# Kernel tuning notes

Hardware: AMD Instinct MI355X
Metric: run time of the kernel (lower is better)

Reference implementation:

```python
"""Hybrid interleaved decoder trunk: layer i uses token mixer (i mod 3) -- RG-LRU recurrence, chunked causal spatial-gating MLP, or short gated convolution -- and every layer is followed by a squared-ReLU MLP. Pre-RMSNorm, plain residual adds, final RMSNorm.

Input  x: (BATCH, SEQ, D_MODEL) float32
Output  : (BATCH, SEQ, D_MODEL)
"""
import jax, jax.numpy as jnp
from jax import lax

D_MODEL = 1024
BATCH = 2
SEQ = 8192
DEPTH = 4

N_MIXERS = 3
N_A = (DEPTH + 2) // 3
N_B = (DEPTH + 1) // 3
N_C = DEPTH // 3
D_RNN = 1280
A_HEADS = 16
A_HEAD_DIM = D_RNN // A_HEADS
A_CONV = 4
LRU_C = 8.0
D_SGU = D_MODEL
SGU_CHUNK = 128
SGU_GROUPS = 8
SGU_GROUP_DIM = D_SGU // SGU_GROUPS
D_CONV = D_MODEL
C_CONV = 3
D_FF = 4 * D_MODEL
EPS = 1e-6


def _rmsnorm(x, g):
    x32 = x.astype(jnp.float32)
    y = x32 * lax.rsqrt(jnp.mean(x32 * x32, axis=-1, keepdims=True) + EPS)
    return y.astype(x.dtype) * g


def _causal_dwconv(x, w):
    k = w.shape[0]
    return lax.conv_general_dilated(
        x, w[:, None, :].astype(x.dtype), window_strides=(1,),
        padding=[(k - 1, 0)], dimension_numbers=("NWC", "WIO", "NWC"),
        feature_group_count=x.shape[-1])


def _lru_combine(left, right):
    a_l, b_l = left
    a_r, b_r = right
    return a_l * a_r, a_r * b_l + b_r


def _rglru_mixer(h, w_in, conv_w, conv_b, gate_a_w, gate_a_b, gate_x_w, gate_x_b, lam, w_out):
    b, s, _ = h.shape
    gate, xr = jnp.split(h @ w_in, 2, axis=-1)
    gate = jax.nn.gelu(gate)
    xr = _causal_dwconv(xr, conv_w) + conv_b
    xh = xr.reshape(b, s, A_HEADS, A_HEAD_DIM)
    r = jax.nn.sigmoid(jnp.einsum("bshi,hij->bshj", xh, gate_a_w).reshape(b, s, D_RNN) + gate_a_b)
    ig = jax.nn.sigmoid(jnp.einsum("bshi,hij->bshj", xh, gate_x_w).reshape(b, s, D_RNN) + gate_x_b)
    log_a = -LRU_C * r.astype(jnp.float32) * jax.nn.softplus(-lam.astype(jnp.float32))
    a = jnp.exp(log_a)
    u = jnp.sqrt(-jnp.expm1(2.0 * log_a)) * (ig * xr).astype(jnp.float32)
    _, hs = lax.associative_scan(_lru_combine, (a, u), axis=1)
    return (hs.astype(h.dtype) * gate) @ w_out


def _sgu_mixer(h, w_in, norm_g, w_s, s_bias, w_out):
    b, s, _ = h.shape
    z = jax.nn.gelu(h @ w_in)
    u, v = jnp.split(z, 2, axis=-1)
    v = _rmsnorm(v, norm_g)
    n_chunks = s // SGU_CHUNK
    v = v.reshape(b, n_chunks, SGU_CHUNK, SGU_GROUPS, SGU_GROUP_DIM)
    causal = jnp.tril(jnp.ones((SGU_CHUNK, SGU_CHUNK), dtype=bool))
    w_causal = jnp.where(causal[None], w_s, jnp.zeros((), w_s.dtype))
    mixed = jnp.einsum("gts,bnsgc->bntgc", w_causal, v) + s_bias.T[None, None, :, :, None]
    y = u * mixed.reshape(b, s, D_SGU)
    return y @ w_out


def _shortconv_mixer(h, w_in, conv_w, w_out):
    gb, gc, xv = jnp.split(h @ w_in, 3, axis=-1)
    y = gb * _causal_dwconv(gc * xv, conv_w)
    return y @ w_out


def _sqrelu_mlp(h, w1, w2):
    return jnp.square(jax.nn.relu(h @ w1)) @ w2


def setup_inputs(seed: int = 0) -> dict:
    key = jax.random.key(seed)
    ks = jax.random.split(key, 24)
    f32 = jnp.float32

    def w(k, shape, fan_in):
        return jax.random.normal(k, shape, f32) * (fan_in ** -0.5)

    def gain(k, shape):
        return 1.0 + 0.1 * jax.random.normal(k, shape, f32)

    def bias(k, shape, scale=0.1):
        return scale * jax.random.normal(k, shape, f32)

    a_c = jax.random.uniform(ks[11], (N_A, D_RNN), f32, minval=0.9, maxval=0.999)
    a0 = a_c ** (1.0 / LRU_C)
    a_lambda = jnp.log(a0) - jnp.log1p(-a0)

    return {
        "x": jax.random.normal(ks[0], (BATCH, SEQ, D_MODEL), f32),
        "norm_mix_g": gain(ks[1], (DEPTH, D_MODEL)),
        "norm_mlp_g": gain(ks[2], (DEPTH, D_MODEL)),
        "final_norm_g": gain(ks[3], (D_MODEL,)),
        "a_w_in": w(ks[4], (N_A, D_MODEL, 2 * D_RNN), D_MODEL),
        "a_conv_w": w(ks[5], (N_A, A_CONV, D_RNN), A_CONV),
        "a_conv_b": bias(ks[6], (N_A, D_RNN)),
        "a_gate_a_w": w(ks[7], (N_A, A_HEADS, A_HEAD_DIM, A_HEAD_DIM), A_HEAD_DIM),
        "a_gate_a_b": bias(ks[8], (N_A, D_RNN)),
        "a_gate_x_w": w(ks[9], (N_A, A_HEADS, A_HEAD_DIM, A_HEAD_DIM), A_HEAD_DIM),
        "a_gate_x_b": bias(ks[10], (N_A, D_RNN)),
        "a_lambda": a_lambda,
        "a_w_out": w(ks[12], (N_A, D_RNN, D_MODEL), D_RNN),
        "b_w_in": w(ks[13], (N_B, D_MODEL, 2 * D_SGU), D_MODEL),
        "b_norm_g": gain(ks[14], (N_B, D_SGU)),
        "b_w_s": w(ks[15], (N_B, SGU_GROUPS, SGU_CHUNK, SGU_CHUNK), SGU_CHUNK),
        "b_s_bias": gain(ks[16], (N_B, SGU_GROUPS, SGU_CHUNK)),
        "b_w_out": w(ks[17], (N_B, D_SGU, D_MODEL), D_SGU),
        "c_w_in": w(ks[18], (N_C, D_MODEL, 3 * D_CONV), D_MODEL),
        "c_conv_w": w(ks[19], (N_C, C_CONV, D_CONV), C_CONV),
        "c_w_out": w(ks[20], (N_C, D_CONV, D_MODEL), D_CONV),
        "mlp_w1": w(ks[21], (DEPTH, D_MODEL, D_FF), D_MODEL),
        "mlp_w2": w(ks[22], (DEPTH, D_FF, D_MODEL), D_FF),
    }


def reference(x, norm_mix_g, norm_mlp_g, final_norm_g,
              a_w_in, a_conv_w, a_conv_b, a_gate_a_w, a_gate_a_b, a_gate_x_w, a_gate_x_b, a_lambda, a_w_out,
              b_w_in, b_norm_g, b_w_s, b_s_bias, b_w_out,
              c_w_in, c_conv_w, c_w_out,
              mlp_w1, mlp_w2):
    for i in range(DEPTH):
        kind, j = i % N_MIXERS, i // N_MIXERS
        h = _rmsnorm(x, norm_mix_g[i])
        if kind == 0:
            mix = _rglru_mixer(h, a_w_in[j], a_conv_w[j], a_conv_b[j], a_gate_a_w[j], a_gate_a_b[j],
                               a_gate_x_w[j], a_gate_x_b[j], a_lambda[j], a_w_out[j])
        elif kind == 1:
            mix = _sgu_mixer(h, b_w_in[j], b_norm_g[j], b_w_s[j], b_s_bias[j], b_w_out[j])
        else:
            mix = _shortconv_mixer(h, c_w_in[j], c_conv_w[j], c_w_out[j])
        x = x + mix
        x = x + _sqrelu_mlp(_rmsnorm(x, norm_mlp_g[i]), mlp_w1[i], mlp_w2[i])
    return _rmsnorm(x, final_norm_g)
```

## Files before the change

kernel.hip:

```cpp
#include <hip/hip_runtime.h>
#include <hip/hip_cooperative_groups.h>
#include <cstdio>
#include <cstdint>
namespace cg = cooperative_groups;

#ifndef PHMASK
#define PHMASK 0xFFFFFFFFu
#endif
#ifndef REP_0
#define REP_0 1
#endif
#ifndef REP_1
#define REP_1 1
#endif
#ifndef REP_2
#define REP_2 1
#endif
#ifndef REP_3
#define REP_3 1
#endif
#ifndef REP_4
#define REP_4 1
#endif
#ifndef REP_5
#define REP_5 1
#endif
#ifndef REP_6
#define REP_6 1
#endif
#ifndef REP_7
#define REP_7 1
#endif
#ifndef REP_8
#define REP_8 1
#endif
#ifndef REP_9
#define REP_9 1
#endif
#ifndef REP_10
#define REP_10 1
#endif
#ifndef REP_11
#define REP_11 1
#endif
#ifndef REP_12
#define REP_12 1
#endif
#ifndef MK_MULTI
#define MK_MULTI 0
#endif

#define LAS __attribute__((address_space(3)))
typedef unsigned short bf16_t;
typedef short bf16x8 __attribute__((ext_vector_type(8)));
typedef float f32x4 __attribute__((ext_vector_type(4)));
typedef float f32x2 __attribute__((ext_vector_type(2)));
typedef unsigned u32x4 __attribute__((ext_vector_type(4)));
typedef unsigned u32x2 __attribute__((ext_vector_type(2)));

constexpr int SEQ = 8192, M = 2 * SEQ, D = 1024, DR = 1280, FF = 4096, NH = 16, HD = 80;
constexpr float EPS = 1e-6f, LOG2E = 1.4426950408889634f;
constexpr int NPHASE = 26;

constexpr size_t MiB = 1u << 20;
constexpr size_t WS_SSP = 0;
constexpr size_t WS_GW = 1 * MiB;
constexpr size_t WS_BAR = 1 * MiB + 983040;
constexpr size_t WS_WSB = 2 * MiB;
constexpr size_t WS_W = 2 * MiB + 256 * 1024;
constexpr size_t W_AWIN = WS_W, W_AWOUT = WS_W + 10 * MiB, W_BWIN = WS_W + 15 * MiB, W_BWOUT = WS_W + 19 * MiB, W_CWIN = WS_W + 21 * MiB,
                 W_CWOUT = WS_W + 27 * MiB, W_W1 = WS_W + 29 * MiB, W_W2 = WS_W + 61 * MiB;
constexpr size_t WS_XB = WS_W + 93 * MiB;
constexpr size_t WS_BIG = WS_XB + 32 * MiB;
constexpr size_t WS_END = WS_BIG + 128 * MiB;
constexpr size_t A_G = 0, A_XR = 40 * MiB, A_Y = 80 * MiB, A_AGG = 120 * MiB, A_CARRY = 124 * MiB;
constexpr size_t B_U = 0, B_V = 32 * MiB, B_Y = 64 * MiB, B_SSV = 96 * MiB;
constexpr size_t C_GCX = 0, C_Y = 96 * MiB;

constexpr int LDS_BYTES = 147456;

namespace pg8 {
constexpr int BM = 256, BK = 64, HALF = 128, HTB = HALF * BK * 2, STAGE_BYTES = 8 * HTB, NXCD = 8, WGM = 8;
__host__ __device__ __forceinline__ int lds_byte(int r, int c) { const int st = (r >> 4) * 2 + (c >> 5), rr = r & 15, cc = c & 31, ob = rr * 64 + cc * 2; return st * 1024 + (ob ^ (((ob >> 9) & 1) << 5)); }
__host__ __device__ __forceinline__ void stage_rc(int b, int& R, int& C) { const int st = b / 1024, sb = b % 1024, swz = sb ^ (((sb >> 9) & 1) << 5); R = (st >> 1) * 16 + swz / 64; C = (st & 1) * 32 + (swz % 64) / 2; }
__host__ __device__ __forceinline__ int perm32(int rho) { const int n = rho >> 4, i = rho & 15; return 8 * (i >> 2) + 4 * n + (i & 3); }

struct Unit { int pm, pn; };
struct Gemm { const bf16_t* A; const bf16_t* Bt; int M, N, K; };

struct StaticOrder {
    int nM, nN, nwg, G, c;
    __host__ __device__ void init(int M_, int N_, int G_, int c_) { nM = M_ / BM; nN = N_ / BM; nwg = nM * nN; G = G_; c = c_; }
    __host__ __device__ bool next(int i, Unit& u) const {
        const long L = (long)i * G + c; if (L >= nwg) return false;
        int wgid = (int)L; { const int q = nwg / NXCD, r = nwg % NXCD, xcd = wgid % NXCD, off = wgid / NXCD; wgid = (xcd < r ? xcd * (q + 1) : r * (q + 1) + (xcd - r) * q) + off; }
        const int nig = WGM * nN, gid = wgid / nig, fm = gid * WGM, gsz = (nM - fm) < WGM ? (nM - fm) : WGM;
        u.pm = fm + ((wgid % nig) % gsz); u.pn = (wgid % nig) / gsz; return true;
    }
};

__device__ __forceinline__ unsigned cvt_pk_bf16(float lo, float hi) { unsigned r; asm volatile("v_cvt_pk_bf16_f32 %0, %1, %2" : "=v"(r) : "v"(lo), "v"(hi)); return r; }
__device__ __forceinline__ float fast_rcp(float x) { return __builtin_amdgcn_rcpf(x); }
__device__ __forceinline__ float fast_exp2(float x) { return __builtin_amdgcn_exp2f(x); }
__device__ __forceinline__ float sigmoidf_(float z) { return fast_rcp(1.0f + fast_exp2(-LOG2E * z)); }
__device__ __forceinline__ float gelu_tanh(float x) { const float z = x * (1.0f + 0.044715f * x * x); return x * fast_rcp(1.0f + fast_exp2(-2.0f * 0.7978845608028654f * LOG2E * z)); }

__device__ __forceinline__ float row_rs(const float* ssp, int row, int fq) {
    const f32x4 p = *(const f32x4*)(ssp + (size_t)row * 16 + 4 * fq);
    float s = (p[0] + p[1]) + (p[2] + p[3]);
    s += __shfl_xor(s, 16); s += __shfl_xor(s, 32);
    return __builtin_amdgcn_rsqf(s * (1.0f / 1024.0f) + EPS);
}

template <int MODE> struct EpiAct {
    static constexpr bool PERM = true, AFTER_DRAIN = false;
// ... 142 lines not shown
#undef PG8_MMA
#undef PG8_WAIT_V
#undef PG8_WAIT_L
#undef PG8_BAR
#undef PG8_SCHED
}
}
using pg8::cvt_pk_bf16;

__device__ __forceinline__ float bf_lo(unsigned w) { return __uint_as_float(w << 16); }
__device__ __forceinline__ float bf_hi(unsigned w) { return __uint_as_float(w & 0xffff0000u); }
__device__ __forceinline__ float wave_sum(float v) {
#pragma unroll
    for (int o = 1; o < 64; o <<= 1) v += __shfl_xor(v, o);
    return v;
}
#define LDS_WAIT() asm volatile("s_waitcnt lgkmcnt(0)" ::: "memory")

struct Args { const float* in[23]; float* out; unsigned char* ws; int lo, hi; };

struct P0Item { const float* W; const float* gain; bf16_t* WT; int K, N, k0, n0; };
__device__ __forceinline__ P0Item p0_decode(const Args& a, unsigned char* ws, int it) {
    P0Item d; d.gain = nullptr; int r = it;
    if (r < 2560)        { const int j = r / 1280; r -= j * 1280; d.W = a.in[4] + (size_t)j * D * 2 * DR; d.gain = a.in[1] + (size_t)(3 * j) * D; d.WT = (bf16_t*)(ws + W_AWIN) + (size_t)j * D * 2 * DR; d.K = D; d.N = 2 * DR; }
    else if (r < 3840)   { r -= 2560; const int j = r / 640; r -= j * 640; d.W = a.in[12] + (size_t)j * DR * D; d.WT = (bf16_t*)(ws + W_AWOUT) + (size_t)j * DR * D; d.K = DR; d.N = D; }
    else if (r < 4864)   { r -= 3840; d.W = a.in[13]; d.gain = a.in[1] + 1 * D; d.WT = (bf16_t*)(ws + W_BWIN); d.K = D; d.N = 2 * D; }
    else if (r < 5376)   { r -= 4864; d.W = a.in[17]; d.WT = (bf16_t*)(ws + W_BWOUT); d.K = D; d.N = D; }
    else if (r < 6912)   { r -= 5376; d.W = a.in[18]; d.gain = a.in[1] + 2 * D; d.WT = (bf16_t*)(ws + W_CWIN); d.K = D; d.N = 3 * D; }
    else if (r < 7424)   { r -= 6912; d.W = a.in[20]; d.WT = (bf16_t*)(ws + W_CWOUT); d.K = D; d.N = D; }
    else if (r < 15616)  { r -= 7424; const int i = r >> 11; r &= 2047; d.W = a.in[21] + (size_t)i * D * FF; d.gain = a.in[2] + (size_t)i * D; d.WT = (bf16_t*)(ws + W_W1) + (size_t)i * D * FF; d.K = D; d.N = FF; }
    else                 { r -= 15616; const int i = r >> 11; r &= 2047; d.W = a.in[22] + (size_t)i * FF * D; d.WT = (bf16_t*)(ws + W_W2) + (size_t)i * FF * D; d.K = FF; d.N = D; }
    const int nblk = d.N / 32; d.k0 = 64 * (r / nblk); d.n0 = 32 * (r % nblk);
    return d;
}
constexpr int P0_NITEMS = 23808;
__device__ __forceinline__ void p0_load(const P0Item& d, int lane, f32x4 (&R)[8]) {
    const float* p = d.W + (size_t)(d.k0 + (lane >> 3)) * d.N + d.n0 + 4 * (lane & 7);
#pragma unroll
    for (int i = 0; i < 8; ++i) R[i] = __builtin_nontemporal_load((const f32x4*)(p + (size_t)(8 * i) * d.N));
}
__device__ __forceinline__ void p0_store(const P0Item& d, int lane, const f32x4 (&R)[8], LAS float* scr) {
#pragma unroll
    for (int i = 0; i < 8; ++i) { const int kk = 8 * i + (lane >> 3); const float gk = d.gain ? d.gain[d.k0 + kk] : 1.0f; LAS float* s = scr + kk * 33 + 4 * (lane & 7);
        s[0] = R[i][0] * gk; s[1] = R[i][1] * gk; s[2] = R[i][2] * gk; s[3] = R[i][3] * gk; }
    LDS_WAIT(); asm volatile("" ::: "memory");
    const int c = lane & 7;
#pragma unroll
    for (int j = 0; j < 4; ++j) { const int n = (lane >> 3) + 8 * j; const LAS float* s = scr + (8 * c) * 33 + n;
        u32x4 o; o.x = cvt_pk_bf16(s[0 * 33], s[1 * 33]); o.y = cvt_pk_bf16(s[2 * 33], s[3 * 33]); o.z = cvt_pk_bf16(s[4 * 33], s[5 * 33]); o.w = cvt_pk_bf16(s[6 * 33], s[7 * 33]);
        *(u32x4*)(d.WT + (size_t)(d.n0 + n) * d.K + d.k0 + 8 * c) = o; }
    LDS_WAIT(); asm volatile("" ::: "memory");
}

template <bool PASS2>
__device__ __forceinline__ void a_unit(int u, int lane, const bf16_t* XR, const bf16_t* G, bf16_t* Y, float* AGG, const float* CARRY,
                                       const float* conv_w, const float* conv_b, const bf16_t* GW, const float* ga_b, const float* gx_b, const float* lam) {
    const int h = u & 15, cn = u >> 4, row0 = cn * 64;
    const bool first = (cn & 127) == 0;
    const int m = lane & 15, q = lane >> 4;
    const int tl = 16 * (m >> 2) + (m & 3);
    bf16x8 Af[4][3];
#pragma unroll
    for (int ks = 0; ks < 3; ++ks) {
        const int kc0 = 32 * ks + 8 * q; const bool kval = kc0 < HD;
        f32x4 w[4][2], bb[2];
#pragma unroll
        for (int k = 0; k < 4; ++k) { w[k][0] = (f32x4){0.f, 0.f, 0.f, 0.f}; w[k][1] = w[k][0]; }
        bb[0] = (f32x4){0.f, 0.f, 0.f, 0.f}; bb[1] = bb[0];
        if (kval) {
#pragma unroll
            for (int k = 0; k < 4; ++k) { const float* p = conv_w + k * DR + HD * h + kc0; w[k][0] = *(const f32x4*)p; w[k][1] = *(const f32x4*)(p + 4); }
            bb[0] = *(const f32x4*)(conv_b + HD * h + kc0); bb[1] = *(const f32x4*)(conv_b + HD * h + kc0 + 4);
        }
#pragma unroll
        for (int rt = 0; rt < 4; ++rt) {
            f32x4 a0 = bb[0], a1 = bb[1];
#pragma unroll
            for (int k = 0; k < 4; ++k) {
                const int t = tl + 4 * rt - 3 + k;
                u32x4 xv = (u32x4){0u, 0u, 0u, 0u};
                if (kval && !(first && t < 0)) xv = *(const u32x4*)(XR + (long)(row0 + t) * DR + HD * h + kc0);
                a0[0] += w[k][0][0] * bf_lo(xv.x); a0[1] += w[k][0][1] * bf_hi(xv.x); a0[2] += w[k][0][2] * bf_lo(xv.y); a0[3] += w[k][0][3] * bf_hi(xv.y);
                a1[0] += w[k][1][0] * bf_lo(xv.z); a1[1] += w[k][1][1] * bf_hi(xv.z); a1[2] += w[k][1][2] * bf_lo(xv.w); a1[3] += w[k][1][3] * bf_hi(xv.w);
            }
            u32x4 pk; pk.x = cvt_pk_bf16(a0[0], a0[1]); pk.y = cvt_pk_bf16(a0[2], a0[3]); pk.z = cvt_pk_bf16(a1[0], a1[1]); pk.w = cvt_pk_bf16(a1[2], a1[3]);
            Af[rt][ks] = __builtin_bit_cast(bf16x8, pk);
        }
    }
#pragma unroll 1
    for (int nt = 0; nt < 5; ++nt) {
        const int c = HD * h + 16 * nt + m;
        bf16x8 Ba[3], Bx[3];
#pragma unroll
        for (int ks = 0; ks < 3; ++ks) {
            Ba[ks] = *(const bf16x8*)(GW + ((size_t)((h * 2 + 0) * HD + 16 * nt + m)) * 96 + 32 * ks + 8 * q);
            Bx[ks] = *(const bf16x8*)(GW + ((size_t)((h * 2 + 1) * HD + 16 * nt + m)) * 96 + 32 * ks + 8 * q);
        }
        bf16x8 Iq;
#pragma unroll
        for (int j = 0; j < 8; ++j) Iq[j] = (8 * q + j == 16 * (nt & 1) + m) ? (short)0x3F80 : (short)0;
        f32x4 ar[4], ax[4], ac[4];
#pragma unroll
        for (int rt = 0; rt < 4; ++rt) {
            ar[rt] = (f32x4){0.f, 0.f, 0.f, 0.f}; ax[rt] = ar[rt]; ac[rt] = ar[rt];
#pragma unroll
            for (int ks = 0; ks < 3; ++ks) {
                ar[rt] = __builtin_amdgcn_mfma_f32_16x16x32_bf16(Af[rt][ks], Ba[ks], ar[rt], 0, 0, 0);
                ax[rt] = __builtin_amdgcn_mfma_f32_16x16x32_bf16(Af[rt][ks], Bx[ks], ax[rt], 0, 0, 0);
            }
            const bf16x8 Asel = (nt < 2) ? Af[rt][0] : ((nt < 4) ? Af[rt][1] : Af[rt][2]);
            ac[rt] = __builtin_amdgcn_mfma_f32_16x16x32_bf16(Asel, Iq, ac[rt], 0, 0, 0);
        }
        const float ba = ga_b[c], bx = gx_b[c];
        const float kc = -8.0f * log1pf(__expf(-lam[c])) * LOG2E;
        float hl = 0.f, ca = 1.f; float hs[16], cs[16];
#pragma unroll
        for (int rt = 0; rt < 4; ++rt)
#pragma unroll
            for (int i = 0; i < 4; ++i) {
                const float r = pg8::sigmoidf_(ar[rt][i] + ba), ig = pg8::sigmoidf_(ax[rt][i] + bx);
                const float a = pg8::fast_exp2(r * kc);
                const float mult = __builtin_amdgcn_sqrtf(fmaxf(1.0f - a * a, 0.f));
                const float uu = mult * ig * ac[rt][i];
                hl = a * hl + uu; ca *= a;
                if (PASS2) { hs[4 * rt + i] = hl; cs[4 * rt + i] = ca; }
            }
        const float A0 = __shfl(ca, m), H0 = __shfl(hl, m), A1 = __shfl(ca, m + 16), H1 = __shfl(hl, m + 16), A2 = __shfl(ca, m + 32), H2 = __shfl(hl, m + 32);
        if (!PASS2) {
            const float A3 = __shfl(ca, m + 48), H3 = __shfl(hl, m + 48);
            float s = H0; s = A1 * s + H1; s = A2 * s + H2; s = A3 * s + H3;
            const float P = (A0 * A1) * (A2 * A3);
            if (q == 0) *(f32x2*)(AGG + ((size_t)cn * DR + c) * 2) = (f32x2){P, s};
        } else {
            const float s0 = CARRY[(size_t)cn * DR + c];
            const float s1 = A0 * s0 + H0, s2 = A1 * s1 + H1, s3 = A2 * s2 + H2;
            const float sq = q == 0 ? s0 : (q == 1 ? s1 : (q == 2 ? s2 : s3));
#pragma unroll
            for (int st = 0; st < 16; ++st) {
                const size_t off = (size_t)(row0 + 16 * q + st) * DR + c;
                const float hv = hs[st] + cs[st] * sq;
                const float gv = __uint_as_float((unsigned)G[off] << 16);
                Y[off] = (bf16_t)(cvt_pk_bf16(hv * gv, 0.f) & 0xffffu);
            }
        }
    }
}

constexpr int LDV = 136;
__device__ __forceinline__ void sgu_unit(LAS unsigned char* lds, int u, int tid, int lane, int wave, const bf16_t* U, const bf16_t* V, bf16_t* Y,
                                         const float* ssv, const float* ng, const bf16_t* WSb, const float* sbias) {
    const int g = u & 7, cn = u >> 3, row0 = cn * 128;
    LAS bf16_t* vt = (LAS bf16_t*)lds;
    {
        const int c0 = 8 * (tid & 15);
        const f32x4 g0 = *(const f32x4*)(ng + g * 128 + c0), g1 = *(const f32x4*)(ng + g * 128 + c0 + 4);
#pragma unroll
        for (int i = 0; i < 2; ++i) {
            const int s = 2 * ((tid >> 4) + 32 * i);
            const u32x4 va = *(const u32x4*)(V + (size_t)(row0 + s) * D + g * 128 + c0), vb = *(const u32x4*)(V + (size_t)(row0 + s + 1) * D + g * 128 + c0);
            float sa = 0.f, sb = 0.f;
#pragma unroll
            for (int k = 0; k < 4; ++k) { const f32x4 pa = *(const f32x4*)(ssv + (size_t)(row0 + s) * 16 + 4 * k), pb = *(const f32x4*)(ssv + (size_t)(row0 + s + 1) * 16 + 4 * k);
                sa += (pa[0] + pa[1]) + (pa[2] + pa[3]); sb += (pb[0] + pb[1]) + (pb[2] + pb[3]); }
            const float ra = __builtin_amdgcn_rsqf(sa * (1.0f / 1024.0f) + EPS), rb = __builtin_amdgcn_rsqf(sb * (1.0f / 1024.0f) + EPS);
            LAS unsigned* dst = (LAS unsigned*)(vt + s);
            dst[(c0 + 0) * (LDV / 2)] = cvt_pk_bf16(bf_lo(va.x) * ra * g0[0], bf_lo(vb.x) * rb * g0[0]);
            dst[(c0 + 1) * (LDV / 2)] = cvt_pk_bf16(bf_hi(va.x) * ra * g0[1], bf_hi(vb.x) * rb * g0[1]);
            dst[(c0 + 2) * (LDV / 2)] = cvt_pk_bf16(bf_lo(va.y) * ra * g0[2], bf_lo(vb.y) * rb * g0[2]);
            dst[(c0 + 3) * (LDV / 2)] = cvt_pk_bf16(bf_hi(va.y) * ra * g0[3], bf_hi(vb.y) * rb * g0[3]);
            dst[(c0 + 4) * (LDV / 2)] = cvt_pk_bf16(bf_lo(va.z) * ra * g1[0], bf_lo(vb.z) * rb * g1[0]);
            dst[(c0 + 5) * (LDV / 2)] = cvt_pk_bf16(bf_hi(va.z) * ra * g1[1], bf_hi(vb.z) * rb * g1[1]);
            dst[(c0 + 6) * (LDV / 2)] = cvt_pk_bf16(bf_lo(va.w) * ra * g1[2], bf_lo(vb.w) * rb * g1[2]);
            dst[(c0 + 7) * (LDV / 2)] = cvt_pk_bf16(bf_hi(va.w) * ra * g1[3], bf_hi(vb.w) * rb * g1[3]);
        }
    }
    __syncthreads();
    {
        const int m = lane & 15, q = lane >> 4, t = 16 * wave + m, kmax = wave >> 1;
        bf16x8 Bw[4];
#pragma unroll
        for (int ks = 0; ks < 4; ++ks) { Bw[ks] = (bf16x8){0, 0, 0, 0, 0, 0, 0, 0}; if (ks <= kmax) Bw[ks] = *(const bf16x8*)(WSb + ((size_t)(g * 128 + t)) * 128 + 32 * ks + 8 * q); }
        const float bias = sbias[g * 128 + t];
#pragma unroll
        for (int p = 0; p < 4; ++p) {
            f32x4 ac[2];
#pragma unroll
            for (int e = 0; e < 2; ++e) {
                ac[e] = (f32x4){0.f, 0.f, 0.f, 0.f};
                const int cc = 32 * p + 8 * (m >> 2) + 4 * e + (m & 3);
#pragma unroll
                for (int ks = 0; ks < 4; ++ks) if (ks <= kmax) {
                    const bf16x8 Afr = *(const LAS bf16x8*)(vt + cc * LDV + 32 * ks + 8 * q);
                    ac[e] = __builtin_amdgcn_mfma_f32_16x16x32_bf16(Afr, Bw[ks], ac[e], 0, 0, 0);
                }
            }
            const size_t off = (size_t)(row0 + t) * D + g * 128 + 32 * p + 8 * q;
            const u32x4 uv = *(const u32x4*)(U + off);
            u32x4 o;
// ... 33 lines not shown
    for (;;) {
        sum = 0u; cnt = 0u; mine = 0u;
#pragma unroll
        for (unsigned j = 0; j < 16; ++j) { const unsigned c = xb_ld(&bar[XB_XCNT(j)]); sum += c; cnt += (c > 0u) ? 1u : 0u; mine = (j == x) ? c : mine; }
        if (sum == G) break;
        __builtin_amdgcn_s_sleep(1);
        if ((++sp & 255u) == 0u) { if (xb_ld(&bar[XB_TMO])) break; if (sp > XB_SPIN_CAP) { atomicAdd(&bar[XB_TMO], 1u); break; } }
    }
    nloc = mine > 0u ? mine : 1u; nx = cnt > 0u ? cnt : 1u;
}
__device__ __forceinline__ void xcd_barrier(const XcdBarrier& b) {
    asm volatile("s_waitcnt vmcnt(0)" ::: "memory");
    __syncthreads();
    if (threadIdx.x == 0) {
        unsigned* bar = b.bar;
        __builtin_amdgcn_s_waitcnt(0);
        unsigned nloc = b.st[0], nx = b.st[1];
        if (nloc == 0u) { xcd_barrier_complete(bar, b.x, nloc, nx); b.st[0] = nloc; b.st[1] = nx; }
        const unsigned old = xb_add(&bar[XB_XSUB(b.x)], 1u);
        const unsigned gen = old / nloc;
        if (old + 1u == (gen + 1u) * nloc) {
            __builtin_amdgcn_fence(__ATOMIC_RELEASE, "agent");
            asm volatile("s_waitcnt vmcnt(0)" ::: "memory");
            const unsigned og = xb_add(&bar[XB_TOP], 1u);
            const unsigned tg = og / nx;
            if (og + 1u == (tg + 1u) * nx) xb_add(&bar[XB_TOPGEN], 1u);
            else XB_SPIN(xb_ld(&bar[XB_TOPGEN]) == tg, bar);
            __builtin_amdgcn_fence(__ATOMIC_ACQUIRE, "agent");
            xb_add(&bar[XB_XGEN(b.x)], 1u);
            asm volatile("s_waitcnt vmcnt(0)" ::: "memory");
        } else {
            XB_SPIN(xb_ld(&bar[XB_XGEN(b.x)]) == gen, bar);
            __builtin_amdgcn_fence(__ATOMIC_ACQUIRE, "agent");
            asm volatile("s_waitcnt vmcnt(0)" ::: "memory");
        }
    }
    __syncthreads();
}

__global__ void __launch_bounds__(512, 2) trunk_fwd(Args args) {
    extern __shared__ __attribute__((aligned(16))) unsigned char lds_raw[];
    LAS unsigned char* lds = (LAS unsigned char*)lds_raw;
    const int G_ = gridDim.x, bx = blockIdx.x;
    const int NGW = G_ * 8, NGT = G_ * 512;
#define PHASE_IDS() int tid = threadIdx.x; asm volatile("" : "+v"(tid)); const int lane = tid & 63, wave = __builtin_amdgcn_readfirstlane(tid >> 6), gw = bx * 8 + wave, gtid = bx * 512 + tid; (void)lane; (void)wave; (void)gw; (void)gtid
    unsigned char* ws = args.ws;
    float* X = args.out;
    float* SSP = (float*)(ws + WS_SSP);
    bf16_t* XB = (bf16_t*)(ws + WS_XB);
    unsigned char* BIG = ws + WS_BIG;
    const int lo = args.lo, hi = args.hi;
    int ph = 0;
#define RUN() (ph >= lo && ph < hi)
    volatile LAS unsigned* bst = (volatile LAS unsigned*)(lds + 131072);
    if (threadIdx.x < 2) bst[threadIdx.x] = 0u;
    __syncthreads();
    XcdBarrier xbar; xbar.bar = (unsigned*)(ws + WS_BAR); xbar.x = 0; xbar.st = bst;
#define SEAM() do { ++ph; if (ph > lo && ph < hi) { if (ph == 1) { cg::this_grid().sync(); xbar = xcd_barrier_post((unsigned*)(ws + WS_BAR), bst); } else xcd_barrier(xbar); } } while (0)

    _Pragma("unroll 1") for (int rep_ = 0; rep_ < (RUN() ? REP_0 : 0); ++rep_) { PHASE_IDS();
        if (bx == 0) for (int i = tid; i < XCD_BAR_WORDS; i += 512) ((unsigned*)(ws + WS_BAR))[i] = 0u;
        LAS float* scr = (LAS float*)(lds + wave * 16384);
        {
            f32x4 R0[8], R1[8];
            int it = gw;
            if (it < P0_NITEMS) { const P0Item d = p0_decode(args, ws, it); p0_load(d, lane, R0); }
#pragma unroll 1
            for (; it < P0_NITEMS; it += 2 * NGW) {
                const int it1 = it + NGW, it2 = it + 2 * NGW;
                if (it1 < P0_NITEMS) { const P0Item d1 = p0_decode(args, ws, it1); p0_load(d1, lane, R1); }
                { const P0Item d = p0_decode(args, ws, it); p0_store(d, lane, R0, scr); }
                if (it2 < P0_NITEMS) { const P0Item d2 = p0_decode(args, ws, it2); p0_load(d2, lane, R0); }
                if (it1 < P0_NITEMS) { const P0Item d1 = p0_decode(args, ws, it1); p0_store(d1, lane, R1, scr); }
            }
        }
        for (int id = gtid; id < 2 * NH * 2 * HD * 12; id += NGT) {
            const int k8 = id % 12, n = (id / 12) % HD, qq = (id / (12 * HD)) & 1, jh = id / (12 * HD * 2);
            const float* Wg = (qq ? args.in[9] : args.in[7]) + (size_t)jh * HD * HD;
            float v[8];
#pragma unroll
            for (int j = 0; j < 8; ++j) { const int k = 8 * k8 + j; v[j] = (k < HD) ? Wg[k * HD + n] : 0.f; }
            u32x4 o; o.x = cvt_pk_bf16(v[0], v[1]); o.y = cvt_pk_bf16(v[2], v[3]); o.z = cvt_pk_bf16(v[4], v[5]); o.w = cvt_pk_bf16(v[6], v[7]);
            *(u32x4*)((bf16_t*)(ws + WS_GW) + (size_t)id * 8) = o;
        }
        for (int id = gtid; id < 8 * 128 * 16; id += NGT) {
            const int s8 = id & 15, t = (id >> 4) & 127;
            const float* p = args.in[15] + (size_t)id * 8; float v[8];
#pragma unroll
            for (int j = 0; j < 8; ++j) v[j] = (8 * s8 + j <= t) ? p[j] : 0.f;
            u32x4 o; o.x = cvt_pk_bf16(v[0], v[1]); o.y = cvt_pk_bf16(v[2], v[3]); o.z = cvt_pk_bf16(v[4], v[5]); o.w = cvt_pk_bf16(v[6], v[7]);
            *(u32x4*)((bf16_t*)(ws + WS_WSB) + (size_t)id * 8) = o;
        }
        const float* x = args.in[0];
        for (int r = gw; r < M; r += 2 * NGW) {
            const int r1 = r + NGW;
            f32x4 va[4], vb[4];
#pragma unroll
            for (int j = 0; j < 4; ++j) { va[j] = __builtin_nontemporal_load((const f32x4*)(x + (size_t)r * D) + lane + 64 * j); vb[j] = (r1 < M) ? __builtin_nontemporal_load((const f32x4*)(x + (size_t)r1 * D) + lane + 64 * j) : (f32x4){0.f, 0.f, 0.f, 0.f}; }
            float sa = 0.f, sb = 0.f;
            unsigned long long* oa = (unsigned long long*)(XB + (size_t)r * D) + lane; unsigned long long* ob = (unsigned long long*)(XB + (size_t)r1 * D) + lane;
#pragma unroll
            for (int j = 0; j < 4; ++j) {
                sa += (va[j][0] * va[j][0] + va[j][1] * va[j][1]) + (va[j][2] * va[j][2] + va[j][3] * va[j][3]);
                sb += (vb[j][0] * vb[j][0] + vb[j][1] * vb[j][1]) + (vb[j][2] * vb[j][2] + vb[j][3] * vb[j][3]);
                oa[64 * j] = (unsigned long long)cvt_pk_bf16(va[j][0], va[j][1]) | ((unsigned long long)cvt_pk_bf16(va[j][2], va[j][3]) << 32);
                if (r1 < M) ob[64 * j] = (unsigned long long)cvt_pk_bf16(vb[j][0], vb[j][1]) | ((unsigned long long)cvt_pk_bf16(vb[j][2], vb[j][3]) << 32);
            }
            sa = wave_sum(sa); sb = wave_sum(sb);
            if (lane < 16) { SSP[(size_t)r * 16 + lane] = (lane == 0) ? sa : 0.f; if (r1 < M) SSP[(size_t)r1 * 16 + lane] = (lane == 0) ? sb : 0.f; }
        }
    }
    SEAM();

#pragma unroll 1
    for (int L = 0; L < 4; ++L) {
        const int kind = L % 3, j = L / 3;
        const float* xbase = (L == 0) ? args.in[0] : X;
        const bf16_t* Ymix; const bf16_t* Wout; int Kout;
        if (kind == 0) {
            bf16_t* Gb = (bf16_t*)(BIG + A_G); bf16_t* XRb = (bf16_t*)(BIG + A_XR); bf16_t* Yb = (bf16_t*)(BIG + A_Y);
            float* AGG = (float*)(BIG + A_AGG); float* CARRY = (float*)(BIG + A_CARRY);
            _Pragma("unroll 1") for (int rep_ = 0; rep_ < (RUN() ? REP_1 : 0); ++rep_) { PHASE_IDS();
                pg8::Gemm g{XB, (const bf16_t*)(ws + W_AWIN) + (size_t)j * D * 2 * DR, M, 2 * DR, D}; pg8::StaticOrder S; S.init(M, 2 * DR, G_, bx);
                pg8::EpiAct<0> E{Gb, DR, DR, (size_t)(A_XR - A_G) / 2, SSP, nullptr};
                pg8::gemm_phase<pg8::EpiAct<0>, pg8::StaticOrder>(lds, g, S, E);
            }
            SEAM();
            const float* cw = args.in[5] + (size_t)j * 4 * DR; const float* cb = args.in[6] + (size_t)j * DR;
            const bf16_t* GWl = (const bf16_t*)(ws + WS_GW) + (size_t)j * NH * 2 * HD * 96;
            const float* gab = args.in[8] + (size_t)j * DR; const float* gxb = args.in[10] + (size_t)j * DR; const float* lam = args.in[11] + (size_t)j * DR;
            _Pragma("unroll 1") for (int rep_ = 0; rep_ < (RUN() ? REP_2 : 0); ++rep_) { PHASE_IDS();
#pragma unroll 1
                for (int u = gw; u < 256 * NH; u += NGW) a_unit<false>(u, lane, XRb, Gb, Yb, AGG, CARRY, cw, cb, GWl, gab, gxb, lam);
            }
            SEAM();
            _Pragma("unroll 1") for (int rep_ = 0; rep_ < (RUN() ? REP_3 : 0); ++rep_) { PHASE_IDS();
                if (gtid < 2 * DR) {
                    const int b = gtid / DR, c = gtid % DR; float s = 0.f;
#pragma unroll 1
                    for (int n0 = 0; n0 < 128; n0 += 16) {
                        f32x2 pv[16];
#pragma unroll
                        for (int i = 0; i < 16; ++i) pv[i] = *(const f32x2*)(AGG + ((size_t)(b * 128 + n0 + i) * DR + c) * 2);
#pragma unroll
                        for (int i = 0; i < 16; ++i) { CARRY[(size_t)(b * 128 + n0 + i) * DR + c] = s; s = pv[i][0] * s + pv[i][1]; }
                    }
                }
            }
            SEAM();
            _Pragma("unroll 1") for (int rep_ = 0; rep_ < (RUN() ? REP_4 : 0); ++rep_) { PHASE_IDS();
#pragma unroll 1
                for (int u = gw; u < 256 * NH; u += NGW) a_unit<true>(u, lane, XRb, Gb, Yb, AGG, CARRY, cw, cb, GWl, gab, gxb, lam);
            }
            SEAM();
            Ymix = Yb; Wout = (const bf16_t*)(ws + W_AWOUT) + (size_t)j * DR * D; Kout = DR;
        } else if (kind == 1) {
            bf16_t* Ub = (bf16_t*)(BIG + B_U); bf16_t* Vb = (bf16_t*)(BIG + B_V); bf16_t* Yb = (bf16_t*)(BIG + B_Y); float* SSV = (float*)(BIG + B_SSV);
            _Pragma("unroll 1") for (int rep_ = 0; rep_ < (RUN() ? REP_5 : 0); ++rep_) { PHASE_IDS();
                pg8::Gemm g{XB, (const bf16_t*)(ws + W_BWIN), M, 2 * D, D}; pg8::StaticOrder S; S.init(M, 2 * D, G_, bx);
                pg8::EpiAct<2> E{Ub, D, D, (size_t)(B_V - B_U) / 2, SSP, SSV};
                pg8::gemm_phase<pg8::EpiAct<2>, pg8::StaticOrder>(lds, g, S, E);
            }
            SEAM();
            _Pragma("unroll 1") for (int rep_ = 0; rep_ < (RUN() ? REP_6 : 0); ++rep_) { PHASE_IDS();
#pragma unroll 1
                for (int u = bx; u < 128 * 8; u += G_) sgu_unit(lds, u, tid, lane, wave, Ub, Vb, Yb, SSV, args.in[14], (const bf16_t*)(ws + WS_WSB), args.in[16]);
            }
            SEAM();
            Ymix = Yb; Wout = (const bf16_t*)(ws + W_BWOUT); Kout = D;
        } else {
            bf16_t* GCX = (bf16_t*)(BIG + C_GCX); bf16_t* Yb = (bf16_t*)(BIG + C_Y);
            _Pragma("unroll 1") for (int rep_ = 0; rep_ < (RUN() ? REP_7 : 0); ++rep_) { PHASE_IDS();
                pg8::Gemm g{XB, (const bf16_t*)(ws + W_CWIN), M, 3 * D, D}; pg8::StaticOrder S; S.init(M, 3 * D, G_, bx);
                pg8::EpiAct<3> E{GCX, 3 * D, 0, 0, SSP, nullptr};
                pg8::gemm_phase<pg8::EpiAct<3>, pg8::StaticOrder>(lds, g, S, E);
            }
            SEAM();
            _Pragma("unroll 1") for (int rep_ = 0; rep_ < (RUN() ? REP_8 : 0); ++rep_) { PHASE_IDS();
                const float* cw = args.in[19];
                for (int id = gtid; id < (M / 16) * 128; id += NGT) {
                    const int cgp = id & 127, r = id >> 7, c0 = 8 * cgp, rowb = r * 16;
                    f32x4 w[3][2];
#pragma unroll
                    for (int k = 0; k < 3; ++k) { w[k][0] = *(const f32x4*)(cw + k * D + c0); w[k][1] = *(const f32x4*)(cw + k * D + c0 + 4); }
                    float p2[8], p1[8];
#pragma unroll
                    for (int jj = 0; jj < 8; ++jj) { p2[jj] = 0.f; p1[jj] = 0.f; }
                    if ((rowb & (SEQ - 1)) != 0) {
                        const u32x4 ga = *(const u32x4*)(GCX + (size_t)(rowb - 2) * 3 * D + D + c0), xa = *(const u32x4*)(GCX + (size_t)(rowb - 2) * 3 * D + 2 * D + c0);
                        const u32x4 gb_ = *(const u32x4*)(GCX + (size_t)(rowb - 1) * 3 * D + D + c0), xb_ = *(const u32x4*)(GCX + (size_t)(rowb - 1) * 3 * D + 2 * D + c0);
                        p2[0] = bf_lo(ga.x) * bf_lo(xa.x); p2[1] = bf_hi(ga.x) * bf_hi(xa.x); p2[2] = bf_lo(ga.y) * bf_lo(xa.y); p2[3] = bf_hi(ga.y) * bf_hi(xa.y);
                        p2[4] = bf_lo(ga.z) * bf_lo(xa.z); p2[5] = bf_hi(ga.z) * bf_hi(xa.z); p2[6] = bf_lo(ga.w) * bf_lo(xa.w); p2[7] = bf_hi(ga.w) * bf_hi(xa.w);
                        p1[0] = bf_lo(gb_.x) * bf_lo(xb_.x); p1[1] = bf_hi(gb_.x) * bf_hi(xb_.x); p1[2] = bf_lo(gb_.y) * bf_lo(xb_.y); p1[3] = bf_hi(gb_.y) * bf_hi(xb_.y);
                        p1[4] = bf_lo(gb_.z) * bf_lo(xb_.z); p1[5] = bf_hi(gb_.z) * bf_hi(xb_.z); p1[6] = bf_lo(gb_.w) * bf_lo(xb_.w); p1[7] = bf_hi(gb_.w) * bf_hi(xb_.w);
                    }
#pragma unroll 4
                    for (int t = 0; t < 16; ++t) {
                        const size_t ro = (size_t)(rowb + t) * 3 * D + c0;
                        const u32x4 bb = *(const u32x4*)(GCX + ro), gc = *(const u32x4*)(GCX + ro + D), xv = *(const u32x4*)(GCX + ro + 2 * D);
                        float p0[8], gbv[8];
                        p0[0] = bf_lo(gc.x) * bf_lo(xv.x); p0[1] = bf_hi(gc.x) * bf_hi(xv.x); p0[2] = bf_lo(gc.y) * bf_lo(xv.y); p0[3] = bf_hi(gc.y) * bf_hi(xv.y);
                        p0[4] = bf_lo(gc.z) * bf_lo(xv.z); p0[5] = bf_hi(gc.z) * bf_hi(xv.z); p0[6] = bf_lo(gc.w) * bf_lo(xv.w); p0[7] = bf_hi(gc.w) * bf_hi(xv.w);
                        gbv[0] = bf_lo(bb.x); gbv[1] = bf_hi(bb.x); gbv[2] = bf_lo(bb.y); gbv[3] = bf_hi(bb.y); gbv[4] = bf_lo(bb.z); gbv[5] = bf_hi(bb.z); gbv[6] = bf_lo(bb.w); gbv[7] = bf_hi(bb.w);
                        float y[8];
#pragma unroll
// ... 69 lines not shown
```

Measured before the change: 2.163 ms.

## Restructure RG-LRU scan into block units with LDS staging and fused carry computation

Replaces the per-wave RG-LRU chunk units with per-block units that stage gate weights, per-channel constants and input rows in LDS. Output rows go out as coalesced 16-byte stores through LDS instead of scalar bf16 writes. The separate carry-propagation phase and its grid barrier are removed: each block in the second pass recomputes its own carry from the chunk aggregates using a segmented in-LDS reduction. This cuts two phases and uncoalesced global traffic, at the cost of redundant aggregate reads and more LDS use, which now extends past 131072 bytes.

```diff
diff --git a/kernel.hip b/kernel.hip
--- a/kernel.hip
+++ b/kernel.hip
@@ -60,7 +60,7 @@
 
 constexpr int SEQ = 8192, M = 2 * SEQ, D = 1024, DR = 1280, FF = 4096, NH = 16, HD = 80;
 constexpr float EPS = 1e-6f, LOG2E = 1.4426950408889634f;
-constexpr int NPHASE = 26;
+constexpr int NPHASE = 24;
 
 constexpr size_t MiB = 1u << 20;
 constexpr size_t WS_SSP = 0;
@@ -309,98 +309,163 @@
     LDS_WAIT(); asm volatile("" ::: "memory");
 }
 
+namespace amid {
+constexpr int GWS = 104;
+constexpr int OFF_GW = 0, OFF_CONST = 160 * GWS * 2  , OFF_CARRY = OFF_CONST + 8 * 80 * 4, OFF_SEG = OFF_CARRY + 16 * 80 * 4, OFF_WAVE = 45056, WAVE_BYTES = 10880;
+static_assert(OFF_SEG + 6 * 80 * 2 * 4 <= OFF_WAVE && OFF_WAVE + 8 * WAVE_BYTES <= 131072 + 1024, "amid LDS map");
+}
 template <bool PASS2>
-__device__ __forceinline__ void a_unit(int u, int lane, const bf16_t* XR, const bf16_t* G, bf16_t* Y, float* AGG, const float* CARRY,
-                                       const float* conv_w, const float* conv_b, const bf16_t* GW, const float* ga_b, const float* gx_b, const float* lam) {
-    const int h = u & 15, cn = u >> 4, row0 = cn * 64;
-    const bool first = (cn & 127) == 0;
+__device__ __forceinline__ void a_block(LAS unsigned char* lds, int bu, int tid, int lane, int wave, const bf16_t* XR, const bf16_t* G, bf16_t* Y, float* AGG,
+                                        const float* conv_w, const float* conv_b, const bf16_t* GW, const float* ga_b, const float* gx_b, const float* lam) {
+    using namespace amid;
+    const int h = bu & 15, gI = bu >> 4;
+    LAS float* CST = (LAS float*)(lds + OFF_CONST);
+    LAS float* CAR = (LAS float*)(lds + OFF_CARRY);
+    for (int i = tid; i < 160 * 12; i += 512) { const int row = i / 12, ch = i % 12;
+        *(LAS u32x4*)(lds + OFF_GW + row * (GWS * 2) + ch * 16) = *(const u32x4*)(GW + ((size_t)(h * 160 + row)) * 96 + ch * 8); }
+    if (tid < 80) { const int c = HD * h + tid;
+        CST[0 * 80 + tid] = ga_b[c]; CST[1 * 80 + tid] = gx_b[c]; CST[2 * 80 + tid] = -8.0f * log1pf(__expf(-lam[c])) * LOG2E;
+        CST[3 * 80 + tid] = conv_w[0 * DR + c]; CST[4 * 80 + tid] = conv_w[1 * DR + c]; CST[5 * 80 + tid] = conv_w[2 * DR + c]; CST[6 * 80 + tid] = conv_w[3 * DR + c]; CST[7 * 80 + tid] = conv_b[c]; }
+    if (PASS2) {
+        const int cf = 16 * gI, cb0 = cf & ~127, nprev = cf - cb0, Ls = (nprev + 5) / 6;
+        LAS float* SEG = (LAS float*)(lds + OFF_SEG);
+        if (tid < 480) {
+            const int c = tid % 80, sg = tid / 80, st0 = cb0 + sg * Ls, en = (st0 + Ls < cf) ? st0 + Ls : cf;
+            f32x2 pv[19];
+#pragma unroll
+            for (int i = 0; i < 19; ++i) { const int idx = st0 + i; pv[i] = (idx < en) ? *(const f32x2*)(AGG + ((size_t)idx * DR + HD * h + c) * 2) : (f32x2){1.f, 0.f}; }
+            float P = 1.f, H = 0.f;
+#pragma unroll
+            for (int i = 0; i < 19; ++i) { H = pv[i][0] * H + pv[i][1]; P *= pv[i][0]; }
+            SEG[(sg * 80 + c) * 2] = P; SEG[(sg * 80 + c) * 2 + 1] = H;
+        }
+        __syncthreads();
+        if (tid < 80) {
+            f32x2 pv[16];
+#pragma unroll
+            for (int i = 0; i < 16; ++i) pv[i] = *(const f32x2*)(AGG + ((size_t)(cf + i) * DR + HD * h + tid) * 2);
+            float s = 0.f;
+#pragma unroll
+            for (int sg = 0; sg < 6; ++sg) s = SEG[(sg * 80 + tid) * 2] * s + SEG[(sg * 80 + tid) * 2 + 1];
+#pragma unroll
+            for (int i = 0; i < 16; ++i) { CAR[i * 80 + tid] = s; s = pv[i][0] * s + pv[i][1]; }
+        }
+    }
+    __syncthreads();
+    LAS unsigned char* Rb = lds + OFF_WAVE + wave * WAVE_BYTES;
     const int m = lane & 15, q = lane >> 4;
     const int tl = 16 * (m >> 2) + (m & 3);
-    bf16x8 Af[4][3];
-#pragma unroll
-    for (int ks = 0; ks < 3; ++ks) {
-        const int kc0 = 32 * ks + 8 * q; const bool kval = kc0 < HD;
-        f32x4 w[4][2], bb[2];
-#pragma unroll
-        for (int k = 0; k < 4; ++k) { w[k][0] = (f32x4){0.f, 0.f, 0.f, 0.f}; w[k][1] = w[k][0]; }
-        bb[0] = (f32x4){0.f, 0.f, 0.f, 0.f}; bb[1] = bb[0];
-        if (kval) {
-#pragma unroll
-            for (int k = 0; k < 4; ++k) { const float* p = conv_w + k * DR + HD * h + kc0; w[k][0] = *(const f32x4*)p; w[k][1] = *(const f32x4*)(p + 4); }
-            bb[0] = *(const f32x4*)(conv_b + HD * h + kc0); bb[1] = *(const f32x4*)(conv_b + HD * h + kc0 + 4);
-        }
-#pragma unroll
-        for (int rt = 0; rt < 4; ++rt) {
-            f32x4 a0 = bb[0], a1 = bb[1];
-#pragma unroll
-            for (int k = 0; k < 4; ++k) {
-                const int t = tl + 4 * rt - 3 + k;
-                u32x4 xv = (u32x4){0u, 0u, 0u, 0u};
-                if (kval && !(first && t < 0)) xv = *(const u32x4*)(XR + (long)(row0 + t) * DR + HD * h + kc0);
-                a0[0] += w[k][0][0] * bf_lo(xv.x); a0[1] += w[k][0][1] * bf_hi(xv.x); a0[2] += w[k][0][2] * bf_lo(xv.y); a0[3] += w[k][0][3] * bf_hi(xv.y);
-                a1[0] += w[k][1][0] * bf_lo(xv.z); a1[1] += w[k][1][1] * bf_hi(xv.z); a1[2] += w[k][1][2] * bf_lo(xv.w); a1[3] += w[k][1][3] * bf_hi(xv.w);
-            }
-            u32x4 pk; pk.x = cvt_pk_bf16(a0[0], a0[1]); pk.y = cvt_pk_bf16(a0[2], a0[3]); pk.z = cvt_pk_bf16(a1[0], a1[1]); pk.w = cvt_pk_bf16(a1[2], a1[3]);
-            Af[rt][ks] = __builtin_bit_cast(bf16x8, pk);
-        }
-    }
 #pragma unroll 1
-    for (int nt = 0; nt < 5; ++nt) {
-        const int c = HD * h + 16 * nt + m;
-        bf16x8 Ba[3], Bx[3];
+    for (int it = 0; it < 2; ++it) {
+        const int cn = 16 * gI + 8 * it + wave, row0 = cn * 64;
+        const bool first = (cn & 127) == 0;
+        int ln = lane; asm volatile("" : "+v"(ln));
+        u32x4 xr[11];
+#pragma unroll
+        for (int i = 0; i < 11; ++i) { const int id = ln + 64 * i, r = id / 10, ch = id - r * 10;
+            xr[i] = (u32x4){0u, 0u, 0u, 0u};
+            if (id < 670 && !(first && r < 3)) xr[i] = *(const u32x4*)(XR + (long)(row0 - 3 + r) * DR + HD * h + 8 * ch); }
+#pragma unroll
+        for (int i = 0; i < 11; ++i) { const int id = ln + 64 * i, r = id / 10, ch = id - r * 10; if (id < 670) *(LAS u32x4*)(Rb + r * 160 + 16 * (r >> 4) + 16 * ch) = xr[i]; }
+        asm volatile("s_waitcnt lgkmcnt(0)" ::: "memory");
+        bf16x8 Af[4][3];
 #pragma unroll
         for (int ks = 0; ks < 3; ++ks) {
-            Ba[ks] = *(const bf16x8*)(GW + ((size_t)((h * 2 + 0) * HD + 16 * nt + m)) * 96 + 32 * ks + 8 * q);
-            Bx[ks] = *(const bf16x8*)(GW + ((size_t)((h * 2 + 1) * HD + 16 * nt + m)) * 96 + 32 * ks + 8 * q);
-        }
-        bf16x8 Iq;
-#pragma unroll
-        for (int j = 0; j < 8; ++j) Iq[j] = (8 * q + j == 16 * (nt & 1) + m) ? (short)0x3F80 : (short)0;
-        f32x4 ar[4], ax[4], ac[4];
-#pragma unroll
-        for (int rt = 0; rt < 4; ++rt) {
-            ar[rt] = (f32x4){0.f, 0.f, 0.f, 0.f}; ax[rt] = ar[rt]; ac[rt] = ar[rt];
+            const int kc0 = 32 * ks + 8 * q; const bool kval = kc0 < HD; const int kcl = kval ? kc0 : 0;
+            f32x4 w[4][2], bb[2];
+#pragma unroll
+            for (int k = 0; k < 4; ++k) { w[k][0] = *(const LAS f32x4*)(CST + (3 + k) * 80 + kcl); w[k][1] = *(const LAS f32x4*)(CST + (3 + k) * 80 + kcl + 4); }
+            bb[0] = *(const LAS f32x4*)(CST + 7 * 80 + kcl); bb[1] = *(const LAS f32x4*)(CST + 7 * 80 + kcl + 4);
+#pragma unroll
+            for (int rt = 0; rt < 4; ++rt) {
+                f32x4 a0 = bb[0], a1 = bb[1];
+#pragma unroll
+                for (int k = 0; k < 4; ++k) {
+                    const int ri = tl + 4 * rt + k;
+                    const u32x4 xv = *(const LAS u32x4*)(Rb + ri * 160 + 16 * (ri >> 4) + 2 * kcl);
+                    a0[0] += w[k][0][0] * bf_lo(xv.x); a0[1] += w[k][0][1] * bf_hi(xv.x); a0[2] += w[k][0][2] * bf_lo(xv.y); a0[3] += w[k][0][3] * bf_hi(xv.y);
+                    a1[0] += w[k][1][0] * bf_lo(xv.z); a1[1] += w[k][1][1] * bf_hi(xv.z); a1[2] += w[k][1][2] * bf_lo(xv.w); a1[3] += w[k][1][3] * bf_hi(xv.w);
+                }
+                u32x4 pk; pk.x = cvt_pk_bf16(a0[0], a0[1]); pk.y = cvt_pk_bf16(a0[2], a0[3]); pk.z = cvt_pk_bf16(a1[0], a1[1]); pk.w = cvt_pk_bf16(a1[2], a1[3]);
+                if (!kval) pk = (u32x4){0u, 0u, 0u, 0u};
+                Af[rt][ks] = __builtin_bit_cast(bf16x8, pk);
+            }
+        }
+        if (PASS2) {
+            u32x4 gr[10];
+#pragma unroll
+            for (int i = 0; i < 10; ++i) { const int id = ln + 64 * i, r = id / 10, ch = id - r * 10; gr[i] = *(const u32x4*)(G + (size_t)(row0 + r) * DR + HD * h + 8 * ch); }
+            asm volatile("s_waitcnt lgkmcnt(0)" ::: "memory");
+#pragma unroll
+            for (int i = 0; i < 10; ++i) { const int id = ln + 64 * i, r = id / 10, ch = id - r * 10; *(LAS u32x4*)(Rb + r * 160 + 32 * (r >> 4) + 16 * ch) = gr[i]; }
+            asm volatile("s_waitcnt lgkmcnt(0)" ::: "memory");
+        }
+#pragma unroll 1
+        for (int nt = 0; nt < 5; ++nt) {
+            const int cl = 16 * nt + m;
+            bf16x8 Ba[3], Bx[3];
 #pragma unroll
             for (int ks = 0; ks < 3; ++ks) {
-                ar[rt] = __builtin_amdgcn_mfma_f32_16x16x32_bf16(Af[rt][ks], Ba[ks], ar[rt], 0, 0, 0);
-                ax[rt] = __builtin_amdgcn_mfma_f32_16x16x32_bf16(Af[rt][ks], Bx[ks], ax[rt], 0, 0, 0);
-            }
-            const bf16x8 Asel = (nt < 2) ? Af[rt][0] : ((nt < 4) ? Af[rt][1] : Af[rt][2]);
-            ac[rt] = __builtin_amdgcn_mfma_f32_16x16x32_bf16(Asel, Iq, ac[rt], 0, 0, 0);
-        }
-        const float ba = ga_b[c], bx = gx_b[c];
-        const float kc = -8.0f * log1pf(__expf(-lam[c])) * LOG2E;
-        float hl = 0.f, ca = 1.f; float hs[16], cs[16];
-#pragma unroll
-        for (int rt = 0; rt < 4; ++rt)
-#pragma unroll
-            for (int i = 0; i < 4; ++i) {
-                const float r = pg8::sigmoidf_(ar[rt][i] + ba), ig = pg8::sigmoidf_(ax[rt][i] + bx);
-                const float a = pg8::fast_exp2(r * kc);
-                const float mult = __builtin_amdgcn_sqrtf(fmaxf(1.0f - a * a, 0.f));
-                const float uu = mult * ig * ac[rt][i];
-                hl = a * hl + uu; ca *= a;
-                if (PASS2) { hs[4 * rt + i] = hl; cs[4 * rt + i] = ca; }
-            }
-        const float A0 = __shfl(ca, m), H0 = __shfl(hl, m), A1 = __shfl(ca, m + 16), H1 = __shfl(hl, m + 16), A2 = __shfl(ca, m + 32), H2 = __shfl(hl, m + 32);
-        if (!PASS2) {
-            const float A3 = __shfl(ca, m + 48), H3 = __shfl(hl, m + 48);
-            float s = H0; s = A1 * s + H1; s = A2 * s + H2; s = A3 * s + H3;
-            const float P = (A0 * A1) * (A2 * A3);
-            if (q == 0) *(f32x2*)(AGG + ((size_t)cn * DR + c) * 2) = (f32x2){P, s};
-        } else {
-            const float s0 = CARRY[(size_t)cn * DR + c];
-            const float s1 = A0 * s0 + H0, s2 = A1 * s1 + H1, s3 = A2 * s2 + H2;
-            const float sq = q == 0 ? s0 : (q == 1 ? s1 : (q == 2 ? s2 : s3));
-#pragma unroll
-            for (int st = 0; st < 16; ++st) {
-                const size_t off = (size_t)(row0 + 16 * q + st) * DR + c;
-                const float hv = hs[st] + cs[st] * sq;
-                const float gv = __uint_as_float((unsigned)G[off] << 16);
-                Y[off] = (bf16_t)(cvt_pk_bf16(hv * gv, 0.f) & 0xffffu);
-            }
-        }
-    }
+                Ba[ks] = *(const LAS bf16x8*)(lds + OFF_GW + (cl) * (GWS * 2) + (32 * ks + 8 * q) * 2);
+                Bx[ks] = *(const LAS bf16x8*)(lds + OFF_GW + (80 + cl) * (GWS * 2) + (32 * ks + 8 * q) * 2);
+            }
+            const float ba = CST[0 * 80 + cl], bx = CST[1 * 80 + cl], kc = CST[2 * 80 + cl];
+            bf16x8 Iq;
+#pragma unroll
+            for (int j = 0; j < 8; ++j) Iq[j] = (8 * q + j == 16 * (nt & 1) + m) ? (short)0x3F80 : (short)0;
+            f32x4 ar[4], ax[4], ac[4];
+#pragma unroll
+            for (int rt = 0; rt < 4; ++rt) {
+                ar[rt] = (f32x4){0.f, 0.f, 0.f, 0.f}; ax[rt] = ar[rt]; ac[rt] = ar[rt];
+#pragma unroll
+                for (int ks = 0; ks < 3; ++ks) {
+                    ar[rt] = __builtin_amdgcn_mfma_f32_16x16x32_bf16(Af[rt][ks], Ba[ks], ar[rt], 0, 0, 0);
+                    ax[rt] = __builtin_amdgcn_mfma_f32_16x16x32_bf16(Af[rt][ks], Bx[ks], ax[rt], 0, 0, 0);
+                }
+                const bf16x8 Asel = (nt < 2) ? Af[rt][0] : ((nt < 4) ? Af[rt][1] : Af[rt][2]);
+                ac[rt] = __builtin_amdgcn_mfma_f32_16x16x32_bf16(Asel, Iq, ac[rt], 0, 0, 0);
+            }
+            float hl = 0.f, ca = 1.f; float hs[16], cs[16];
+#pragma unroll
+            for (int rt = 0; rt < 4; ++rt)
+#pragma unroll
+                for (int i = 0; i < 4; ++i) {
+                    const float r = pg8::sigmoidf_(ar[rt][i] + ba), ig = pg8::sigmoidf_(ax[rt][i] + bx);
+                    const float a = pg8::fast_exp2(r * kc);
+                    const float mult = __builtin_amdgcn_sqrtf(fmaxf(1.0f - a * a, 0.f));
+                    const float uu = mult * ig * ac[rt][i];
+                    hl = a * hl + uu; ca *= a;
+                    if (PASS2) { hs[4 * rt + i] = hl; cs[4 * rt + i] = ca; }
+                }
+            const float A0 = __shfl(ca, m), H0 = __shfl(hl, m), A1 = __shfl(ca, m + 16), H1 = __shfl(hl, m + 16), A2 = __shfl(ca, m + 32), H2 = __shfl(hl, m + 32);
+            if (!PASS2) {
+                const float A3 = __shfl(ca, m + 48), H3 = __shfl(hl, m + 48);
+                float s = H0; s = A1 * s + H1; s = A2 * s + H2; s = A3 * s + H3;
+                const float P = (A0 * A1) * (A2 * A3);
+                if (q == 0) *(f32x2*)(AGG + ((size_t)cn * DR + HD * h + cl) * 2) = (f32x2){P, s};
+            } else {
+                const float s0 = CAR[(8 * it + wave) * 80 + cl];
+                const float s1 = A0 * s0 + H0, s2 = A1 * s1 + H1, s3 = A2 * s2 + H2;
+                const float sq = q == 0 ? s0 : (q == 1 ? s1 : (q == 2 ? s2 : s3));
+                LAS bf16_t* gy = (LAS bf16_t*)(Rb + (16 * q) * 160 + 32 * q + 2 * cl);
+#pragma unroll
+                for (int st = 0; st < 16; ++st) {
+                    const float hv = hs[st] + cs[st] * sq;
+                    const float gv = __uint_as_float((unsigned)gy[st * 80] << 16);
+                    gy[st * 80] = (bf16_t)(cvt_pk_bf16(hv * gv, 0.f) & 0xffffu);
+                }
+            }
+        }
+        if (PASS2) {
+            asm volatile("s_waitcnt lgkmcnt(0)" ::: "memory");
+#pragma unroll
+            for (int i = 0; i < 10; ++i) { const int id = ln + 64 * i, r = id / 10, ch = id - r * 10;
+                const u32x4 v = *(const LAS u32x4*)(Rb + r * 160 + 32 * (r >> 4) + 16 * ch);
+                *(u32x4*)(Y + (size_t)(row0 + r) * DR + HD * h + 8 * ch) = v; }
+            asm volatile("s_waitcnt lgkmcnt(0)" ::: "memory");
+        }
+    }
+    __syncthreads();
 }
 
 constexpr int LDV = 136;
@@ -540,7 +605,7 @@
     const int lo = args.lo, hi = args.hi;
     int ph = 0;
 #define RUN() (ph >= lo && ph < hi)
-    volatile LAS unsigned* bst = (volatile LAS unsigned*)(lds + 131072);
+    volatile LAS unsigned* bst = (volatile LAS unsigned*)(lds + 135168);
     if (threadIdx.x < 2) bst[threadIdx.x] = 0u;
     __syncthreads();
     XcdBarrier xbar; xbar.bar = (unsigned*)(ws + WS_BAR); xbar.x = 0; xbar.st = bst;
@@ -607,7 +672,7 @@
         const bf16_t* Ymix; const bf16_t* Wout; int Kout;
         if (kind == 0) {
             bf16_t* Gb = (bf16_t*)(BIG + A_G); bf16_t* XRb = (bf16_t*)(BIG + A_XR); bf16_t* Yb = (bf16_t*)(BIG + A_Y);
-            float* AGG = (float*)(BIG + A_AGG); float* CARRY = (float*)(BIG + A_CARRY);
+            float* AGG = (float*)(BIG + A_AGG);
             _Pragma("unroll 1") for (int rep_ = 0; rep_ < (RUN() ? REP_1 : 0); ++rep_) { PHASE_IDS();
                 pg8::Gemm g{XB, (const bf16_t*)(ws + W_AWIN) + (size_t)j * D * 2 * DR, M, 2 * DR, D}; pg8::StaticOrder S; S.init(M, 2 * DR, G_, bx);
                 pg8::EpiAct<0> E{Gb, DR, DR, (size_t)(A_XR - A_G) / 2, SSP, nullptr};
@@ -619,26 +684,12 @@
             const float* gab = args.in[8] + (size_t)j * DR; const float* gxb = args.in[10] + (size_t)j * DR; const float* lam = args.in[11] + (size_t)j * DR;
             _Pragma("unroll 1") for (int rep_ = 0; rep_ < (RUN() ? REP_2 : 0); ++rep_) { PHASE_IDS();
 #pragma unroll 1
-                for (int u = gw; u < 256 * NH; u += NGW) a_unit<false>(u, lane, XRb, Gb, Yb, AGG, CARRY, cw, cb, GWl, gab, gxb, lam);
-            }
-            SEAM();
-            _Pragma("unroll 1") for (int rep_ = 0; rep_ < (RUN() ? REP_3 : 0); ++rep_) { PHASE_IDS();
-                if (gtid < 2 * DR) {
-                    const int b = gtid / DR, c = gtid % DR; float s = 0.f;
-#pragma unroll 1
-                    for (int n0 = 0; n0 < 128; n0 += 16) {
-                        f32x2 pv[16];
-#pragma unroll
-                        for (int i = 0; i < 16; ++i) pv[i] = *(const f32x2*)(AGG + ((size_t)(b * 128 + n0 + i) * DR + c) * 2);
-#pragma unroll
-                        for (int i = 0; i < 16; ++i) { CARRY[(size_t)(b * 128 + n0 + i) * DR + c] = s; s = pv[i][0] * s + pv[i][1]; }
-                    }
-                }
+                for (int bu = bx; bu < 256; bu += G_) a_block<false>(lds, bu, tid, lane, wave, XRb, Gb, Yb, AGG, cw, cb, GWl, gab, gxb, lam);
             }
             SEAM();
             _Pragma("unroll 1") for (int rep_ = 0; rep_ < (RUN() ? REP_4 : 0); ++rep_) { PHASE_IDS();
 #pragma unroll 1
-                for (int u = gw; u < 256 * NH; u += NGW) a_unit<true>(u, lane, XRb, Gb, Yb, AGG, CARRY, cw, cb, GWl, gab, gxb, lam);
+                for (int bu = bx; bu < 256; bu += G_) a_block<true>(lds, bu, tid, lane, wave, XRb, Gb, Yb, AGG, cw, cb, GWl, gab, gxb, lam);
             }
             SEAM();
             Ymix = Yb; Wout = (const bf16_t*)(ws + W_AWOUT) + (size_t)j * DR * D; Kout = DR;
```

New measurement: 2.016 ms. 1.07x faster.
